# Kernel tuning notes

Hardware: AMD Instinct MI355X
Metric: run time of the kernel (lower is better)

## Reference

```python
"""Hybrid decoder trunk: 4 layers of parallel head-group token mixing + SwiGLU FFN.

Each layer: RMSNorm -> one combined input projection whose columns are split among
four mixers (chunked causal gMLP spatial gating, multi-scale causal pooling,
sliding-window GQA with attention sinks + shared T5 relative bias, stick-breaking
attention) -> per-mixer output RMSNorm -> concat -> one output projection -> residual;
then RMSNorm -> SwiGLU FFN -> residual. Final RMSNorm.

Input  x: (BATCH, SEQ, D_MODEL) float32. Output: (BATCH, SEQ, D_MODEL).
"""
import math
import jax, jax.numpy as jnp
from jax import lax

D_MODEL = 1024
BATCH = 16
SEQ = 2048
DEPTH = 4

HEAD_DIM = 64
N_MIXERS = 4
GROUP_WIDTH = D_MODEL // N_MIXERS
GROUP_HEADS = GROUP_WIDTH // HEAD_DIM
CHUNK = 128
POOL_WINDOWS = (2, 4, 8, 16)
POOL_GROUPS = len(POOL_WINDOWS)
POOL_GROUP_DIM = GROUP_WIDTH // POOL_GROUPS
WINDOW = 128
SWA_Q_HEADS = GROUP_HEADS
SWA_KV_HEADS = 2
SWA_GROUP = SWA_Q_HEADS // SWA_KV_HEADS
SB_HEADS = GROUP_HEADS
SB_BLOCK = 128
N_BUCKETS = 32
MAX_DISTANCE = 128
D_FF = ((8 * D_MODEL // 3 + 255) // 256) * 256
EPS = 1e-6

IN_SIZES = (GROUP_WIDTH, GROUP_WIDTH, GROUP_WIDTH,
            GROUP_WIDTH, SWA_KV_HEADS * HEAD_DIM, SWA_KV_HEADS * HEAD_DIM,
            GROUP_WIDTH, GROUP_WIDTH, GROUP_WIDTH)
D_IN = sum(IN_SIZES)


def _split_points():
    pts, acc = [], 0
    for s in IN_SIZES[:-1]:
        acc += s
        pts.append(acc)
    return pts


def _rmsnorm(x, g):
    xf = x.astype(jnp.float32)
    y = xf * lax.rsqrt(jnp.mean(xf * xf, axis=-1, keepdims=True) + EPS)
    return (y * g.astype(jnp.float32)).astype(x.dtype)


def _layernorm_noaffine(x):
    xf = x.astype(jnp.float32)
    mu = jnp.mean(xf, axis=-1, keepdims=True)
    xc = xf - mu
    y = xc * lax.rsqrt(jnp.mean(xc * xc, axis=-1, keepdims=True) + EPS)
    return y.astype(x.dtype)


def _chunked_sgu(u, v, w_s, b_s):
    """gMLP spatial gating unit inside 128-position chunks, causal.
    u, v: (B,S,GW); w_s: (H,CHUNK,CHUNK); b_s: (H,CHUNK)."""
    B, S, _ = u.shape
    nc = S // CHUNK
    u = jax.nn.gelu(u)
    v = _layernorm_noaffine(jax.nn.gelu(v).reshape(B, nc, CHUNK, GROUP_HEADS, HEAD_DIM))
    causal = jnp.tril(jnp.ones((CHUNK, CHUNK), w_s.dtype))
    w = w_s * causal[None]
    mix = jnp.einsum('hts,bnshd->bnthd', w, v) + b_s.T[None, None, :, :, None]
    return u * mix.reshape(B, S, GROUP_WIDTH)


def _multiscale_pool(p, w_pool, scale):
    """Trailing-window mean (windows 2,4,8,16 per channel group) minus the token,
    per-group linear map, per-channel scale. p: (B,S,GW)."""
    B, S, _ = p.shape
    pg = p.reshape(B, S, POOL_GROUPS, POOL_GROUP_DIM)
    csum = jnp.cumsum(pg.astype(jnp.float32), axis=1)
    csum = jnp.pad(csum, ((0, 0), (1, 0), (0, 0), (0, 0)))
    t = jnp.arange(S)[:, None]
    win = jnp.array(POOL_WINDOWS, jnp.int32)[None, :]
    start = jnp.maximum(t + 1 - win, 0)
    gidx = jnp.arange(POOL_GROUPS)[None, :]
    window_sum = csum[:, 1:] - csum[:, start, gidx]
    count = (t + 1 - start).astype(jnp.float32)
    pooled = window_sum / count[None, :, :, None]
    y = pooled.astype(p.dtype) - pg
    y = jnp.einsum('bsgc,gcd->bsgd', y, w_pool)
    return y.reshape(B, S, GROUP_WIDTH) * scale


def _t5_bucket(dist):
    """Causal T5 bucketing of distance t - s >= 0 into N_BUCKETS log-spaced buckets."""
    max_exact = N_BUCKETS // 2
    df = jnp.maximum(dist, 1).astype(jnp.float32)
    large = max_exact + (jnp.log(df / max_exact) / math.log(MAX_DISTANCE / max_exact)
                         * (N_BUCKETS - max_exact)).astype(jnp.int32)
    large = jnp.minimum(large, N_BUCKETS - 1)
    return jnp.where(dist < max_exact, dist, large)


def _swa_sink_attention(q, k, v, sinks, rel_bias):
    """Sliding-window (128) GQA with per-head sink logits and T5 bias, banded blocks.
    q: (B,S,GW); k,v: (B,S,KV*HD); sinks: (Hq,); rel_bias: (N_BUCKETS,Hq)."""
    B, S, _ = q.shape
    nb = S // WINDOW
    qb = q.reshape(B, nb, WINDOW, SWA_KV_HEADS, SWA_GROUP, HEAD_DIM)
    kb = k.reshape(B, nb, WINDOW, SWA_KV_HEADS, HEAD_DIM)
    vb = v.reshape(B, nb, WINDOW, SWA_KV_HEADS, HEAD_DIM)
    pad = ((0, 0), (1, 0), (0, 0), (0, 0), (0, 0))
    k2 = jnp.concatenate([jnp.pad(kb, pad)[:, :-1], kb], axis=2)
    v2 = jnp.concatenate([jnp.pad(vb, pad)[:, :-1], vb], axis=2)
    logits = jnp.einsum('bnqhgd,bnkhd->bnhgqk', qb, k2,
                        preferred_element_type=jnp.float32) * (HEAD_DIM ** -0.5)
    dist = (jnp.arange(WINDOW)[:, None] + WINDOW) - jnp.arange(2 * WINDOW)[None, :]
    in_window = (dist >= 0) & (dist < WINDOW)
    bias = rel_bias.astype(jnp.float32)[_t5_bucket(jnp.clip(dist, 0, WINDOW - 1))]
    bias = bias.transpose(2, 0, 1).reshape(SWA_KV_HEADS, SWA_GROUP, WINDOW, 2 * WINDOW)
    not_pad = (jnp.arange(nb)[:, None] > 0) | (jnp.arange(2 * WINDOW)[None, :] >= WINDOW)
    mask = in_window[None] & not_pad[:, None, :]
    logits = jnp.where(mask[None, :, None, None], logits + bias, -1e30)
    sink = jnp.broadcast_to(sinks.astype(jnp.float32).reshape(SWA_KV_HEADS, SWA_GROUP, 1, 1),
                            logits.shape[:-1] + (1,))
    probs = jax.nn.softmax(jnp.concatenate([logits, sink], axis=-1), axis=-1)[..., :-1]
    out = jnp.einsum('bnhgqk,bnkhd->bnqhgd', probs.astype(v.dtype), v2)
    return out.reshape(B, S, GROUP_WIDTH)


def _stick_breaking_attention(q, k, v):
    """Strictly causal stick-breaking attention, swept in 128-query blocks.
    A[t,s] = sigmoid(z_ts) * prod_{s<j<t} (1 - sigmoid(z_tj)), in log space.
    q,k,v: (B,S,GW)."""
    B, S, _ = q.shape
    nb = S // SB_BLOCK
    kh = k.reshape(B, S, SB_HEADS, HEAD_DIM)
    vh = v.reshape(B, S, SB_HEADS, HEAD_DIM)
    qb = q.reshape(B, nb, SB_BLOCK, SB_HEADS, HEAD_DIM).transpose(1, 0, 2, 3, 4)
    key_pos = jnp.arange(S)
    scale = HEAD_DIM ** -0.5

    def block(args):
        qblk, n = args
        z = jnp.einsum('bqhd,bkhd->bhqk', qblk, kh,
                       preferred_element_type=jnp.float32) * scale
        q_pos = n * SB_BLOCK + jnp.arange(SB_BLOCK)
        causal = key_pos[None, :] < q_pos[:, None]
        log_1m = jnp.where(causal, jax.nn.log_sigmoid(-z), 0.0)
        tail = lax.cumsum(log_1m, axis=3, reverse=True) - log_1m
        w = jnp.where(causal, jnp.exp(jax.nn.log_sigmoid(z) + tail), 0.0)
        return jnp.einsum('bhqk,bkhd->bqhd', w.astype(v.dtype), vh)

    out = lax.map(block, (qb, jnp.arange(nb)))
    return out.transpose(1, 0, 2, 3, 4).reshape(B, S, GROUP_WIDTH)


def setup_inputs(seed: int = 0) -> dict:
    key = jax.random.key(seed)
    ks = jax.random.split(key, 16)
    f32 = jnp.float32
    nrm = lambda k, shape, s: jax.random.normal(k, shape, f32) * s
    return {
        "x": jax.random.normal(ks[0], (BATCH, SEQ, D_MODEL), f32),
        "w_in": nrm(ks[1], (DEPTH, D_MODEL, D_IN), D_MODEL ** -0.5),
        "w_out": nrm(ks[2], (DEPTH, D_MODEL, D_MODEL), D_MODEL ** -0.5),
        "sgu_w": nrm(ks[3], (DEPTH, GROUP_HEADS, CHUNK, CHUNK), CHUNK ** -0.5),
        "sgu_b": 1.0 + nrm(ks[4], (DEPTH, GROUP_HEADS, CHUNK), 0.02),
        "pool_w": nrm(ks[5], (DEPTH, POOL_GROUPS, POOL_GROUP_DIM, POOL_GROUP_DIM), POOL_GROUP_DIM ** -0.5),
        "pool_scale": 1.0 + nrm(ks[6], (DEPTH, GROUP_WIDTH), 0.02),
        "swa_sinks": nrm(ks[7], (DEPTH, SWA_Q_HEADS), 1.0),
        "rel_bias": nrm(ks[8], (N_BUCKETS, SWA_Q_HEADS), 0.5),
        "mix_out_gain": 1.0 + nrm(ks[9], (DEPTH, D_MODEL), 0.02),
        "norm_mix": 1.0 + nrm(ks[10], (DEPTH, D_MODEL), 0.02),
        "norm_ffn": 1.0 + nrm(ks[11], (DEPTH, D_MODEL), 0.02),
        "w_gate_up": nrm(ks[12], (DEPTH, D_MODEL, 2 * D_FF), D_MODEL ** -0.5),
        "w_down": nrm(ks[13], (DEPTH, D_FF, D_MODEL), D_FF ** -0.5),
        "norm_final": 1.0 + nrm(ks[14], (D_MODEL,), 0.02),
    }


def reference(x, w_in, w_out, sgu_w, sgu_b, pool_w, pool_scale, swa_sinks, rel_bias,
              mix_out_gain, norm_mix, norm_ffn, w_gate_up, w_down, norm_final):
    B, S, _ = x.shape
    splits = _split_points()
    for l in range(DEPTH):
        h = _rmsnorm(x, norm_mix[l])
        proj = h @ w_in[l]
        a_u, a_v, b_in, c_q, c_k, c_v, d_q, d_k, d_v = jnp.split(proj, splits, axis=-1)
        y_a = _chunked_sgu(a_u, a_v, sgu_w[l], sgu_b[l])
        y_b = _multiscale_pool(b_in, pool_w[l], pool_scale[l])
        y_c = _swa_sink_attention(c_q, c_k, c_v, swa_sinks[l], rel_bias)
        y_d = _stick_breaking_attention(d_q, d_k, d_v)
        ycat = jnp.stack([y_a, y_b, y_c, y_d], axis=2)
        ycat = _rmsnorm(ycat, mix_out_gain[l].reshape(N_MIXERS, GROUP_WIDTH))
        x = x + ycat.reshape(B, S, D_MODEL) @ w_out[l]
        h = _rmsnorm(x, norm_ffn[l])
        gate, up = jnp.split(h @ w_gate_up[l], 2, axis=-1)
        x = x + (jax.nn.silu(gate) * up) @ w_down[l]
    return _rmsnorm(x, norm_final)
```

## Files before the change

### kernel.hip

```cpp
#include <hip/hip_runtime.h>
#include <hip/hip_cooperative_groups.h>
#include <cstdio>
#include <cstdint>
namespace cg = cooperative_groups;
namespace pg8 {
#define PG8_LAS __attribute__((address_space(3)))
typedef unsigned short bf16_t;
typedef short bf16x8 __attribute__((ext_vector_type(8)));
typedef float f32x4 __attribute__((ext_vector_type(4)));
typedef unsigned u32x4 __attribute__((ext_vector_type(4)));
constexpr int BM = 256, BK = 64, HALF = 128, HTB = HALF * BK * 2  , STAGE_BYTES = 8 * HTB, NXCD = 8, WGM = 8;

__host__ __device__ __forceinline__ int lds_byte(int r, int c) { const int st = (r >> 4) * 2 + (c >> 5), rr = r & 15, cc = c & 31, ob = rr * 64 + cc * 2; return st * 1024 + (ob ^ (((ob >> 9) & 1) << 5)); }
__host__ __device__ __forceinline__ void stage_rc(int b, int& R, int& C) { const int st = b / 1024, sb = b % 1024, swz = sb ^ (((sb >> 9) & 1) << 5); R = (st >> 1) * 16 + swz / 64; C = (st & 1) * 32 + (swz % 64) / 2; }
__host__ __device__ __forceinline__ int perm32(int rho) { const int n = rho >> 4, i = rho & 15; return 8 * (i >> 2) + 4 * n + (i & 3); }

struct Unit { int pm, pn; };
struct Gemm { const bf16_t* A; const bf16_t* Bt; int M, N, K; };

struct StaticOrder {
    int nM, nN, nwg, G, c;
    __host__ __device__ void init(int M, int N, int G_, int c_) { nM = M / BM; nN = N / BM; nwg = nM * nN; G = G_; c = c_; }
    __host__ __device__ bool next(int i, Unit& u) const {
        const long L = (long)i * G + c; if (L >= nwg) return false;
// ... 241 lines not shown
        if (xin32) {
#pragma unroll
            for (int ai = 0; ai < 2; ++ai)
#pragma unroll
                for (int m = 0; m < 4; ++m) { const int row = row0 + ai * HALF + m * 16; const size_t off = (size_t)row * DM + col0; float q = 0.f;
#pragma unroll
                    for (int bj = 0; bj < 2; ++bj) { const f32x4 r0 = *(const f32x4*)(xin32 + off + bj * HALF), r1 = *(const f32x4*)(xin32 + off + bj * HALF + 4);
                        const f32x4 v0 = r0 + acc[ai][bj][m][0], v1 = r1 + acc[ai][bj][m][1];
                        q += ssq4(v0) + ssq4(v1);
                        u32x4 w; w.x = pk2(v0[0], v0[1]); w.y = pk2(v0[2], v0[3]); w.z = pk2(v1[0], v1[1]); w.w = pk2(v1[2], v1[3]); st16(xb + off + bj * HALF, w); }
                    q += __shfl_xor(q, 16); q += __shfl_xor(q, 32);
                    if (fq == 0) P[(ai * HALF + wr * 64 + m * 16 + fr) * 4 + wc] = q;
                    if (m & 1) CFENCE(); }
        } else {
#pragma unroll
            for (int ai = 0; ai < 2; ++ai) {
                u32x4 rr[4][2];
#pragma unroll
                for (int m = 0; m < 4; ++m)
#pragma unroll
                    for (int bj = 0; bj < 2; ++bj) rr[m][bj] = *(const u32x4*)(xb + (size_t)(row0 + ai * HALF + m * 16) * DM + col0 + bj * HALF);
#pragma unroll
                for (int m = 0; m < 4; ++m) { const int row = row0 + ai * HALF + m * 16; const size_t off = (size_t)row * DM + col0; float q = 0.f;
#pragma unroll
                    for (int bj = 0; bj < 2; ++bj) { const u32x4 t = rr[m][bj];
                        const f32x4 r0 = (f32x4){bflo(t.x), bfhi(t.x), bflo(t.y), bfhi(t.y)}, r1 = (f32x4){bflo(t.z), bfhi(t.z), bflo(t.w), bfhi(t.w)};
                        const f32x4 v0 = r0 + acc[ai][bj][m][0], v1 = r1 + acc[ai][bj][m][1];
                        q += ssq4(v0) + ssq4(v1);
                        if (xout32) { st16(xout32 + off + bj * HALF, __builtin_bit_cast(u32x4, v0)); st16(xout32 + off + bj * HALF + 4, __builtin_bit_cast(u32x4, v1)); }
                        else { u32x4 w; w.x = pk2(v0[0], v0[1]); w.y = pk2(v0[2], v0[3]); w.z = pk2(v1[0], v1[1]); w.w = pk2(v1[2], v1[3]); st16(xb + off + bj * HALF, w); } }
                    q += __shfl_xor(q, 16); q += __shfl_xor(q, 32);
                    if (fq == 0) P[(ai * HALF + wr * 64 + m * 16 + fr) * 4 + wc] = q; }
                CFENCE(); }
        }
        asm volatile("s_waitcnt lgkmcnt(0)" ::: "memory"); __builtin_amdgcn_s_barrier(); asm volatile("" ::: "memory");
        const int t = wr * 256 + wc * 64 + fq * 16 + fr;
        if (t < 256) { const f32x4 pp = *(const LAS f32x4*)(P + t * 4); ss[(size_t)(u.pm * BM + t) * 4 + u.pn] = (pp.x + pp.y) + (pp.z + pp.w); }
    }
};
}

__device__ __forceinline__ void transpose_item(const float* W, int K, int N, bf16_t* WT, const float* gain, int mode, LAS float* scr, int item, int lane) {
    const int nblk = N / 32, kb = item / nblk, nb = item % nblk, k0 = 64 * kb, n0 = 32 * nb;
    const int c = lane & 7;
    f32x4 g0 = {1.f, 1.f, 1.f, 1.f}, g1 = {1.f, 1.f, 1.f, 1.f};
    if (gain) { g0 = *(const f32x4*)(gain + k0 + 8 * c); g1 = *(const f32x4*)(gain + k0 + 8 * c + 4); }
    const float* src = W + (size_t)(k0 + (lane >> 5)) * N + n0 + (lane & 31);
    float v[32];
#pragma unroll
    for (int i = 0; i < 32; ++i) v[i] = __builtin_nontemporal_load(src + (size_t)(2 * i) * N);
#pragma unroll
    for (int i = 0; i < 32; ++i) scr[(2 * i + (lane >> 5)) * 33 + (lane & 31)] = v[i];
    LDSWAIT();
#pragma unroll
    for (int j = 0; j < 4; ++j) { const int n = (lane >> 3) + 8 * j, gn = n0 + n; const LAS float* s = scr + (8 * c) * 33 + n;
        float cs = 1.0f; int row = gn;
        if (mode == 1) { if ((gn >= 768 && gn < 1024) || (gn >= 1280 && gn < 1536)) cs = 0.125f; }
        if (mode == 2) { const int jj = gn < DFF ? gn : gn - DFF; row = 256 * (jj >> 7) + (jj & 127) + (gn < DFF ? 0 : 128); }
        u32x4 o; o.x = pk2(s[0 * 33] * g0[0] * cs, s[1 * 33] * g0[1] * cs); o.y = pk2(s[2 * 33] * g0[2] * cs, s[3 * 33] * g0[3] * cs); o.z = pk2(s[4 * 33] * g1[0] * cs, s[5 * 33] * g1[1] * cs); o.w = pk2(s[6 * 33] * g1[2] * cs, s[7 * 33] * g1[3] * cs);
        *(u32x4*)(WT + (size_t)row * K + k0 + 8 * c) = o; }
    LDSWAIT();
}
__device__ __forceinline__ float wave_sum(float v) {
#pragma unroll
    for (int o = 1; o < 64; o <<= 1) v += __shfl_xor(v, o);
    return v;
}

struct Params {
    const float *x, *w_in, *w_out, *sgu_w, *sgu_b, *pool_w, *pool_scale, *swa_sinks, *rel_bias, *mix_out_gain, *norm_mix, *norm_ffn, *w_gate_up, *w_down, *norm_final;
    float* out; unsigned char* ws;
};


__device__ __forceinline__ void st4(bf16_t* p, const f32x4 y) { u32x2 o; o.x = pk2(y[0], y[1]); o.y = pk2(y[2], y[3]); *(u32x2*)p = o; }
#define VMWAIT() asm volatile("s_waitcnt vmcnt(0)" ::: "memory")
typedef short v4i16_t __attribute__((ext_vector_type(4)));
__device__ __forceinline__ bf16x8 tr_frag(const LAS bf16_t* p, int rows4) {
    const v4i16_t lo = __builtin_amdgcn_ds_read_tr16_b64_v4i16((LAS v4i16_t*)p);
    const v4i16_t hi = __builtin_amdgcn_ds_read_tr16_b64_v4i16((LAS v4i16_t*)(p + rows4));
    return (bf16x8){lo[0], lo[1], lo[2], lo[3], hi[0], hi[1], hi[2], hi[3]};
}

__device__ __forceinline__ void mixer_A(LAS unsigned char* L, const bf16_t* proj, const bf16_t* sguw, const float* sgub, bf16_t* ycat, int b, int ch, int tid, int lane, int w) {
    constexpr int VS = 264;
    LAS bf16_t* VL = (LAS bf16_t*)L;
    const size_t row0 = (size_t)b * SEQ + ch * 128;
    const int c = lane & 15, q = lane >> 4, wv = tid >> 6;
    const int nks = (w >> 1) + 1;
    const size_t trow = row0 + 16 * wv + c;
    const bf16_t* wbase = sguw + (size_t)(16 * wv + c) * 128 + 8 * q;
    const bf16_t* urow = proj + trow * DIN + 4 * q;
    bf16x8 bw[4][4]; u32x2 uu[4][4]; float bias[4];
#pragma unroll
    for (int h = 0; h < 4; ++h) { bias[h] = sgub[h * 128 + 16 * wv + c];
#pragma unroll
        for (int ks = 0; ks < 4; ++ks) if (ks < nks) bw[h][ks] = *(const bf16x8*)(wbase + h * 128 * 128 + 32 * ks);
#pragma unroll
        for (int n = 0; n < 4; ++n) uu[h][n] = *(const u32x2*)(urow + h * 64 + 16 * n); }
    {
        const int tok = tid >> 2, h = tid & 3;
        const bf16_t* src = proj + (row0 + tok) * DIN + 256 + h * 64;
        float v[64]; float s = 0.f;
#pragma unroll
        for (int i = 0; i < 8; ++i) { const u32x4 t = *(const u32x4*)(src + 8 * i);
            v[8 * i + 0] = bflo(t.x); v[8 * i + 1] = bfhi(t.x); v[8 * i + 2] = bflo(t.y); v[8 * i + 3] = bfhi(t.y); v[8 * i + 4] = bflo(t.z); v[8 * i + 5] = bfhi(t.z); v[8 * i + 6] = bflo(t.w); v[8 * i + 7] = bfhi(t.w); }
#pragma unroll
        for (int i = 0; i < 64; ++i) s += v[i];
        const float mean = s * (1.0f / 64.0f); float s2 = 0.f;
#pragma unroll
        for (int i = 0; i < 64; ++i) { v[i] -= mean; s2 += v[i] * v[i]; }
        const float rstd = rsqrtf(s2 * (1.0f / 64.0f) + EPS);
        LAS bf16_t* dst = VL + tok * VS + h * 64;
#pragma unroll
        for (int i = 0; i < 8; ++i) { u32x4 o; o.x = pk2(v[8 * i + 0] * rstd, v[8 * i + 1] * rstd); o.y = pk2(v[8 * i + 2] * rstd, v[8 * i + 3] * rstd); o.z = pk2(v[8 * i + 4] * rstd, v[8 * i + 5] * rstd); o.w = pk2(v[8 * i + 6] * rstd, v[8 * i + 7] * rstd);
            *(LAS u32x4*)(dst + 8 * i) = o; }
    }
    __syncthreads();
    const LAS bf16_t* vbase = VL + (8 * q + (c >> 2)) * VS + 4 * (c & 3);
    f32x4 yv[4][4]; float ssq = 0.f;
#pragma unroll
    for (int h = 0; h < 4; ++h) {
#pragma unroll
        for (int n = 0; n < 4; ++n) yv[h][n] = (f32x4){0.f, 0.f, 0.f, 0.f};
#pragma unroll
        for (int ks = 0; ks < 4; ++ks) if (ks < nks) {
#pragma unroll
            for (int n = 0; n < 4; ++n) { const bf16x8 a = tr_frag(vbase + 32 * ks * VS + h * 64 + 16 * n, 4 * VS); yv[h][n] = MFMA16(a, bw[h][ks], yv[h][n]); }
        }
#pragma unroll
        for (int n = 0; n < 4; ++n) { const u32x2 u2 = uu[h][n];
            f32x4 y; y[0] = bflo(u2.x) * (yv[h][n][0] + bias[h]); y[1] = bfhi(u2.x) * (yv[h][n][1] + bias[h]); y[2] = bflo(u2.y) * (yv[h][n][2] + bias[h]); y[3] = bfhi(u2.y) * (yv[h][n][3] + bias[h]);
            yv[h][n] = y; ssq += ssq4(y); }
    }
    ssq += __shfl_xor(ssq, 16); ssq += __shfl_xor(ssq, 32);
    const float rs = rsqrtf(ssq * (1.0f / 256.0f) + EPS);
    bf16_t* yrow = ycat + trow * DM + 0 + 4 * q;
#pragma unroll
    for (int h = 0; h < 4; ++h)
#pragma unroll
        for (int n = 0; n < 4; ++n) st4(yrow + h * 64 + 16 * n, yv[h][n] * rs);
}

__device__ __forceinline__ void mixer_B(LAS unsigned char* L, const bf16_t* proj, const bf16_t* pwt, const float* pscale, bf16_t* ycat, int b, int ch, int tid, int lane, int w) {
    constexpr int YS = 264;
    LAS bf16_t* PL = (LAS bf16_t*)L;
    LAS bf16_t* Y = (LAS bf16_t*)(L + 76032);
    const size_t row0 = (size_t)b * SEQ + ch * 128;
    const int c = lane & 15, q = lane >> 4, wv = tid >> 6;
    const bf16_t* pbase = pwt + (size_t)c * 64 + 8 * q;
    bf16x8 pw[4][4][2];
#pragma unroll
    for (int g = 0; g < 4; ++g)
#pragma unroll
        for (int n = 0; n < 4; ++n)
#pragma unroll
            for (int ks = 0; ks < 2; ++ks) pw[g][n][ks] = *(const bf16x8*)(pbase + (g * 64 + 16 * n) * 64 + 32 * ks);
    {
        u32x4 t[9];
#pragma unroll
        for (int i = 0; i < 9; ++i) { const int id = tid + 512 * i, r = id >> 5, cc = id & 31; t[i] = (u32x4){0u, 0u, 0u, 0u};
            if (id < 143 * 32 && (ch > 0 || r >= 15)) t[i] = *(const u32x4*)(proj + (row0 - 15 + r) * DIN + 512 + 8 * cc); }
#pragma unroll
        for (int i = 0; i < 9; ++i) { const int id = tid + 512 * i, r = id >> 5, cc = id & 31; if (id < 143 * 32) *(LAS u32x4*)(PL + r * YS + 8 * cc) = t[i]; }
    }
    __syncthreads();
    {
        const int cc = tid & 31, t0 = (tid >> 5) * 8; const int win = 2 << (cc >> 3);
        const LAS bf16_t* col = PL + 15 * YS + 8 * cc;
        float S[8];
#pragma unroll
        for (int e = 0; e < 8; ++e) S[e] = 0.f;
#pragma unroll 1
        for (int j = 0; j < win; ++j) { const u32x4 t = *(const LAS u32x4*)(col + (t0 - j) * YS);
            S[0] += bflo(t.x); S[1] += bfhi(t.x); S[2] += bflo(t.y); S[3] += bfhi(t.y); S[4] += bflo(t.z); S[5] += bfhi(t.z); S[6] += bflo(t.w); S[7] += bfhi(t.w); }
#pragma unroll
        for (int i = 0; i < 8; ++i) { const int t = t0 + i; const u32x4 pt = *(const LAS u32x4*)(col + t * YS);
            const float p0 = bflo(pt.x), p1 = bfhi(pt.x), p2 = bflo(pt.y), p3 = bfhi(pt.y), p4 = bflo(pt.z), p5 = bfhi(pt.z), p6 = bflo(pt.w), p7 = bfhi(pt.w);
            if (i > 0) { const u32x4 po = *(const LAS u32x4*)(col + (t - win) * YS);
                S[0] += p0 - bflo(po.x); S[1] += p1 - bfhi(po.x); S[2] += p2 - bflo(po.y); S[3] += p3 - bfhi(po.y); S[4] += p4 - bflo(po.z); S[5] += p5 - bfhi(po.z); S[6] += p6 - bflo(po.w); S[7] += p7 - bfhi(po.w); }
            const int tseq = ch * 128 + t; const int cnt = (tseq + 1 < win) ? (tseq + 1) : win; const float inv = 1.0f / (float)cnt;
            u32x4 o; o.x = pk2(S[0] * inv - p0, S[1] * inv - p1); o.y = pk2(S[2] * inv - p2, S[3] * inv - p3); o.z = pk2(S[4] * inv - p4, S[5] * inv - p5); o.w = pk2(S[6] * inv - p6, S[7] * inv - p7);
            *(LAS u32x4*)(Y + t * YS + 8 * cc) = o; }
    }
    __syncthreads();
    const size_t trow = row0 + 16 * wv + c; float ssq = 0.f;
    const LAS bf16_t* ybase = Y + (16 * wv + c) * YS + 8 * q;
    f32x4 yv[4][4];
#pragma unroll
    for (int g = 0; g < 4; ++g) {
#pragma unroll
        for (int n = 0; n < 4; ++n) yv[g][n] = (f32x4){0.f, 0.f, 0.f, 0.f};
#pragma unroll
        for (int ks = 0; ks < 2; ++ks) { const bf16x8 bfrag = *(const LAS bf16x8*)(ybase + g * 64 + 32 * ks);
#pragma unroll
            for (int n = 0; n < 4; ++n) yv[g][n] = MFMA16(pw[g][n][ks], bfrag, yv[g][n]); }
#pragma unroll
        for (int n = 0; n < 4; ++n) { const f32x4 sc = *(const f32x4*)(pscale + g * 64 + 16 * n + 4 * q); yv[g][n] = yv[g][n] * sc; ssq += ssq4(yv[g][n]); }
    }
    ssq += __shfl_xor(ssq, 16); ssq += __shfl_xor(ssq, 32);
    const float rs = rsqrtf(ssq * (1.0f / 256.0f) + EPS);
    bf16_t* yrow = ycat + trow * DM + 256 + 4 * q;
#pragma unroll
    for (int g = 0; g < 4; ++g)
#pragma unroll
        for (int n = 0; n < 4; ++n) st4(yrow + g * 64 + 16 * n, yv[g][n] * rs);
}

__device__ __forceinline__ bf16x8 tr_frag_perm(const LAS bf16_t* p, int rows16) {
    const v4i16_t lo = __builtin_amdgcn_ds_read_tr16_b64_v4i16((LAS v4i16_t*)p);
    const v4i16_t hi = __builtin_amdgcn_ds_read_tr16_b64_v4i16((LAS v4i16_t*)(p + rows16));
    return (bf16x8){lo[0], lo[1], lo[2], lo[3], hi[0], hi[1], hi[2], hi[3]};
}
__device__ __forceinline__ bf16x8 pack8(const f32x4 a, const f32x4 b) { u32x4 o; o.x = pk2(a[0], a[1]); o.y = pk2(a[2], a[3]); o.z = pk2(b[0], b[1]); o.w = pk2(b[2], b[3]); return __builtin_bit_cast(bf16x8, o); }

__device__ __forceinline__ void mixer_C(LAS unsigned char* L, const bf16_t* proj, const float* sinks, const float* rel_bias, bf16_t* ycat, int b, int qb, int tid, int lane, int w) {
    constexpr int KS = 144;
    const int wv = tid >> 6;
    LAS bf16_t* KL = (LAS bf16_t*)L;
    LAS bf16_t* VL = (LAS bf16_t*)(L + 73728);
    LAS float* BT = (LAS float*)(L + 152064);
    const size_t row0 = (size_t)b * SEQ + qb * 128;
    const int c = lane & 15, q = lane >> 4;
    const size_t trow = row0 + 16 * wv + c;
    {
        const int skey = tid >> 1, shalf = tid & 1; const bool okk = (qb > 0) || (skey >= 128);
        const bf16_t* ksrc = proj + (row0 - 128 + skey) * DIN + 1024 + shalf * 64;
        u32x4 kr[8], vr[8];
#pragma unroll
        for (int i = 0; i < 8; ++i) { kr[i] = (u32x4){0u, 0u, 0u, 0u}; vr[i] = (u32x4){0u, 0u, 0u, 0u}; if (okk) { kr[i] = *(const u32x4*)(ksrc + 8 * i); vr[i] = *(const u32x4*)(ksrc + 128 + 8 * i); } }
        { const int j = tid >> 7, dist = tid & 127; int bucket = dist;
          if (dist >= 16) { const int lg = 16 + (int)(__logf((float)dist * (1.0f / 16.0f)) / 2.0794415416798357f * 16.0f); bucket = lg < 31 ? lg : 31; }
          BT[j * 128 + dist] = rel_bias[bucket * 4 + j];
          if (tid < 288) *(LAS u32x4*)(VL + 256 * KS + 8 * tid) = (u32x4){0u, 0u, 0u, 0u}; }
#pragma unroll
        for (int i = 0; i < 8; ++i) { *(LAS u32x4*)(KL + skey * KS + shalf * 64 + 8 * i) = kr[i]; *(LAS u32x4*)(VL + skey * KS + shalf * 64 + 8 * i) = vr[i]; }
    }
    bf16x8 qf[4][2];
#pragma unroll
    for (int j = 0; j < 4; ++j)
#pragma unroll
        for (int ks = 0; ks < 2; ++ks) qf[j][ks] = *(const bf16x8*)(proj + trow * DIN + 768 + j * 64 + 32 * ks + 8 * q);
    __syncthreads();
    const LAS bf16_t* kbase = KL + (16 * wv + c) * KS + 8 * q;
    const LAS bf16_t* vbase = VL + (16 * wv + 4 * q + (c >> 2)) * KS + 4 * (c & 3);
    f32x4 yv[4][4]; float ssq = 0.f;
#pragma unroll
    for (int j = 0; j < 4; ++j) { const int kvh = j >> 1;
        f32x4 z[9];
#pragma unroll
        for (int kti = 0; kti < 9; ++kti) { z[kti] = (f32x4){0.f, 0.f, 0.f, 0.f};
#pragma unroll
            for (int ks = 0; ks < 2; ++ks) { const bf16x8 a = *(const LAS bf16x8*)(kbase + 16 * kti * KS + kvh * 64 + 32 * ks); z[kti] = MFMA16(a, qf[j][ks], z[kti]); } }
        const float sink = sinks[j]; const LAS float* bt = BT + j * 128;
        int zz; asm volatile("v_mov_b32 %0, 0" : "=v"(zz));
        const int cz = c + zz; const int klo = (qb > 0) ? (cz + 1) : max(cz + 1, 128 - 16 * w), khi = cz + 128;
        float mx = sink;
#pragma unroll
        for (int kti = 0; kti < 9; ++kti)
#pragma unroll
            for (int r = 0; r < 4; ++r) { const int kl = 16 * kti + 4 * q + r; const int dist = 128 + cz - kl; const bool valid = (unsigned)(kl - klo) <= (unsigned)(khi - klo);
                const float bb = bt[dist & 127]; const float v = valid ? (z[kti][r] + bb) : -1e30f; z[kti][r] = v; mx = fmaxf(mx, v); }
        mx = fmaxf(mx, __shfl_xor(mx, 16)); mx = fmaxf(mx, __shfl_xor(mx, 32));
        float sum = 0.f;
#pragma unroll
        for (int kti = 0; kti < 9; ++kti)
#pragma unroll
            for (int r = 0; r < 4; ++r) { const float p = (z[kti][r] > -1e29f) ? fexp(z[kti][r] - mx) : 0.f; z[kti][r] = p; sum += p; }
        sum += __shfl_xor(sum, 16); sum += __shfl_xor(sum, 32);
        const float inv = 1.0f / (sum + fexp(sink - mx));
#pragma unroll
        for (int n = 0; n < 4; ++n) yv[j][n] = (f32x4){0.f, 0.f, 0.f, 0.f};
#pragma unroll
        for (int ks = 0; ks < 5; ++ks) { const f32x4 zero4 = {0.f, 0.f, 0.f, 0.f};
            const bf16x8 bfrag = pack8(z[2 * ks] * inv, (ks < 4) ? (z[(ks < 4) ? 2 * ks + 1 : 0] * inv) : zero4);
#pragma unroll
            for (int n = 0; n < 4; ++n) { const bf16x8 a = tr_frag_perm(vbase + 32 * ks * KS + kvh * 64 + 16 * n, 16 * KS); yv[j][n] = MFMA16(a, bfrag, yv[j][n]); } }
#pragma unroll
        for (int n = 0; n < 4; ++n) ssq += ssq4(yv[j][n]);
    }
    ssq += __shfl_xor(ssq, 16); ssq += __shfl_xor(ssq, 32);
    const float rs = rsqrtf(ssq * (1.0f / 256.0f) + EPS);
    bf16_t* yrow = ycat + trow * DM + 512 + 4 * q;
#pragma unroll
    for (int j = 0; j < 4; ++j)
#pragma unroll
        for (int n = 0; n < 4; ++n) st4(yrow + j * 64 + 16 * n, yv[j][n] * rs);
}

#ifndef D_CUT
#define D_CUT 2.0e-9f
#endif
__device__ __forceinline__ void mixer_D(LAS unsigned char* L, const bf16_t* proj, bf16_t* ycat, int b, int qb64, int tid, int lane, int w) {
    constexpr int KS = 272;
    constexpr int TILE = 64 * KS;
    const int wv = tid >> 6;
    LAS bf16_t* KL = (LAS bf16_t*)L;
    LAS bf16_t* VL = (LAS bf16_t*)(L + 69632);
    LAS float* RED = (LAS float*)(L + 139264);
    volatile LAS unsigned* FLG = (volatile LAS unsigned*)(L + 139776);
    const int rg = wv & 3, hp = wv >> 2, c = lane & 15, q = lane >> 4;
    const size_t seq0 = (size_t)b * SEQ; const size_t trow = seq0 + qb64 * 64 + 16 * rg + c;
    const int skey = tid >> 3, spart = tid & 7;
    const bf16_t* ksrc0 = proj + (seq0 + skey) * DIN + 1536 + spart * 32;
    LAS bf16_t* kdst = KL + skey * KS + spart * 32;
    LAS bf16_t* vdst = VL + skey * KS + spart * 32;
    u32x4 kr[4], vr[4];
    { const bf16_t* ksrc = ksrc0 + (size_t)qb64 * 64 * DIN;
#pragma unroll
        for (int i = 0; i < 4; ++i) { kr[i] = *(const u32x4*)(ksrc + 8 * i); vr[i] = *(const u32x4*)(ksrc + 256 + 8 * i); } }
    bf16x8 qf[2][2];
#pragma unroll
    for (int hh = 0; hh < 2; ++hh)
// ... 172 lines not shown
    __syncthreads();
}

#ifndef REP_SYNC
#define REP_SYNC 1
#endif
#define GSYNC() do { for (int _r = 0; _r < REP_SYNC; ++_r) xcd_barrier(xbar); } while (0)
__global__ void __launch_bounds__(NTHR, 2) fwd_megakernel(Params p) {
    extern __shared__ __attribute__((aligned(16))) unsigned char lds[];
    cg::grid_group grid = cg::this_grid();
    LAS unsigned char* L = (LAS unsigned char*)lds;
    const int tid = threadIdx.x, lane = tid & 63, wave = __builtin_amdgcn_readfirstlane(tid >> 6);
    const int G = gridDim.x, bx = blockIdx.x;
    unsigned char* ws = p.ws;
    bf16_t* Win_t = (bf16_t*)(ws + WS_WIN); bf16_t* Wout_t = (bf16_t*)(ws + WS_WOUT); bf16_t* Wgu_t = (bf16_t*)(ws + WS_WGU); bf16_t* Wdn_t = (bf16_t*)(ws + WS_WDN);
    bf16_t* SGUW = (bf16_t*)(ws + WS_SGUW); bf16_t* PWT = (bf16_t*)(ws + WS_PWT); float* SSQ = (float*)(ws + WS_SS);
    bf16_t* XB = (bf16_t*)(ws + WS_XB); bf16_t* PROJ = (bf16_t*)(ws + WS_PROJ); bf16_t* YCAT = (bf16_t*)(ws + WS_YCAT); bf16_t* HID = (bf16_t*)(ws + WS_HID);

    volatile LAS unsigned* xst = (volatile LAS unsigned*)(L + LDS_BYTES - 16);
    if (tid < 4) xst[tid] = 0u;
    unsigned* barw = (unsigned*)(ws + WS_BAR);
    if (bx == 0) for (int i = tid; i < XCD_BAR_WORDS; i += NTHR) __hip_atomic_store(barw + i, 0u, __ATOMIC_RELAXED, __HIP_MEMORY_SCOPE_AGENT);
#ifndef REP_P0
#define REP_P0 1
#endif
    for (int rep0 = 0; rep0 < REP_P0; ++rep0) {
        LAS float* scr = (LAS float*)(L + wave * 16384);
        const int gw = bx * 8 + wave, NGW = G * 8;
        constexpr int I_IN = (DM / 64) * (DIN / 32), I_OUT = (DM / 64) * (DM / 32), I_GU = (DM / 64) * (2 * DFF / 32), I_DN = (DFF / 64) * (DM / 32), I_L = I_IN + I_OUT + I_GU + I_DN;
        for (int it = gw; it < DEPTH * I_L; it += NGW) {
            const int l = it / I_L; int r = it % I_L;
            if (r < I_IN) { transpose_item(p.w_in + (size_t)l * DM * DIN, DM, DIN, Win_t + (size_t)l * DIN * DM, p.norm_mix + l * DM, 1, scr, r, lane); continue; } r -= I_IN;
            if (r < I_OUT) { transpose_item(p.w_out + (size_t)l * DM * DM, DM, DM, Wout_t + (size_t)l * DM * DM, p.mix_out_gain + l * DM, 0, scr, r, lane); continue; } r -= I_OUT;
            if (r < I_GU) { transpose_item(p.w_gate_up + (size_t)l * DM * 2 * DFF, DM, 2 * DFF, Wgu_t + (size_t)l * 2 * DFF * DM, p.norm_ffn + l * DM, 2, scr, r, lane); continue; } r -= I_GU;
            transpose_item(p.w_down + (size_t)l * DFF * DM, DFF, DM, Wdn_t + (size_t)l * DM * DFF, nullptr, 0, scr, r, lane);
        }
        for (int m = 2 * gw; m < M; m += 2 * NGW) {
            const f32x4* xr = (const f32x4*)(p.x + (size_t)m * DM) + lane; u32x2* o8 = (u32x2*)(XB + (size_t)m * DM) + lane; f32x4 v[2][4];
#pragma unroll
            for (int r = 0; r < 2; ++r)
#pragma unroll
                for (int j = 0; j < 4; ++j) v[r][j] = __builtin_nontemporal_load(xr + r * 256 + 64 * j);
#pragma unroll
            for (int r = 0; r < 2; ++r) { float s = 0.f;
#pragma unroll
                for (int j = 0; j < 4; ++j) { const f32x4 t = v[r][j]; s += ssq4(t); u32x2 o; o.x = pk2(t.x, t.y); o.y = pk2(t.z, t.w); o8[r * 256 + 64 * j] = o; }
                s = wave_sum(s);
                if (lane < 4) SSQ[(size_t)(m + r) * 4 + lane] = (lane == 0) ? s : 0.f; }
        }
        const int gt = bx * NTHR + tid, NGT = G * NTHR;
        for (int e = gt; e < DEPTH * 4 * 128 * 128 / 8; e += NGT) { const int s0 = (e & 15) * 8, t = (e >> 4) & 127; const float* src = p.sgu_w + (size_t)e * 8;
            const f32x4 a = *(const f32x4*)src, bq = *(const f32x4*)(src + 4); float v[8] = {a.x, a.y, a.z, a.w, bq.x, bq.y, bq.z, bq.w};
#pragma unroll
            for (int i = 0; i < 8; ++i) v[i] = (s0 + i <= t) ? v[i] : 0.f;
            u32x4 o; o.x = pk2(v[0], v[1]); o.y = pk2(v[2], v[3]); o.z = pk2(v[4], v[5]); o.w = pk2(v[6], v[7]); *(u32x4*)(SGUW + (size_t)e * 8) = o; }
        for (int e = gt; e < DEPTH * 4 * 64 * 64; e += NGT) { const int cc = e & 63, d = (e >> 6) & 63, lg = e >> 12; PWT[e] = f2bf(p.pool_w[((size_t)lg * 64 + cc) * 64 + d]); }
    }
    grid.sync();
    const XcdBarrier xbar = xcd_barrier_post(barw, xst);

    for (int l = 0; l < DEPTH; ++l) {
#ifndef REP_P1
#define REP_P1 1
#endif
#ifndef NO_P1
        for (int rep = 0; rep < REP_P1; ++rep) { int zk; asm volatile("s_mov_b32 %0, 0" : "=s"(zk)); pg8::Gemm g{XB, Win_t + (size_t)l * DIN * DM, M, DIN, DM + zk}; pg8::StaticOrder S; S.init(M, DIN, G + zk, bx); LAS float* RT = (LAS float*)(L + 135168); if (tid == 0) ((volatile LAS int*)(RT + 256))[0] = -1; __syncthreads(); pg8::EpiIn E{PROJ, SSQ, RT};
          pg8::gemm_phase<pg8::EpiIn, pg8::StaticOrder, true, true>(L, g, S, E, zk); }
#endif
        GSYNC();
#ifndef REP_MIX
#define REP_MIX 1
#endif
#ifndef REP_D
#define REP_D 1
#endif
        for (int rep = 0; rep < REP_MIX; ++rep)
        for (int u0 = bx; u0 < 256; u0 += G) {
            const int u = (G == 256) ? (((u0 & 7) << 5) | (u0 >> 3)) : u0; const int b = u >> 4, ch = u & 15;
            __syncthreads();
#ifndef REP_A
#define REP_A 1
#endif
#ifndef NO_A
            for (int rp = 0; rp < REP_A; ++rp) { __syncthreads(); int zt; asm volatile("v_mov_b32 %0, 0" : "=v"(zt)); const int t2 = tid + zt; mixer_A(L, PROJ, SGUW + (size_t)l * 4 * 128 * 128, p.sgu_b + l * 4 * 128, YCAT, b, ch, t2, t2 & 63, __builtin_amdgcn_readfirstlane(t2 >> 6)); }
#endif
            __syncthreads();
#ifndef REP_B
#define REP_B 1
#endif
#ifndef NO_B
            for (int rp = 0; rp < REP_B; ++rp) { __syncthreads(); int zt; asm volatile("v_mov_b32 %0, 0" : "=v"(zt)); const int t2 = tid + zt; mixer_B(L, PROJ, PWT + (size_t)l * 4 * 64 * 64, p.pool_scale + l * 256, YCAT, b, ch, t2, t2 & 63, __builtin_amdgcn_readfirstlane(t2 >> 6)); }
#endif
            __syncthreads();
#ifndef REP_C
#define REP_C 1
#endif
#ifndef NO_C
            for (int rp = 0; rp < REP_C; ++rp) { __syncthreads(); int zt; asm volatile("v_mov_b32 %0, 0" : "=v"(zt)); const int t2 = tid + zt; mixer_C(L, PROJ, p.swa_sinks + l * 4, p.rel_bias, YCAT, b, ch, t2, t2 & 63, __builtin_amdgcn_readfirstlane(t2 >> 6)); }
#endif
            __syncthreads();
#ifndef NO_D
#pragma unroll 1
            for (int hf = 0; hf < 2 * REP_D; ++hf) { int zt; asm volatile("v_mov_b32 %0, 0" : "=v"(zt)); const int t2 = tid + zt; mixer_D(L, PROJ, YCAT, b, (hf & 1) ? 31 - ch : ch, t2, t2 & 63, __builtin_amdgcn_readfirstlane(t2 >> 6)); __syncthreads(); }
#endif
        }
        GSYNC();
#ifndef NO_P3
        { int zk; asm volatile("s_mov_b32 %0, 0" : "=s"(zk)); pg8::Gemm g{YCAT, Wout_t + (size_t)l * DM * DM, M, DM, DM + zk}; pg8::StaticOrder S; S.init(M, DM, G + zk, bx); pg8::EpiRes E{l == 0 ? p.x : nullptr, nullptr, XB, SSQ, (LAS float*)(L + 131072)};
          pg8::gemm_phase<pg8::EpiRes, pg8::StaticOrder, true, true>(L, g, S, E, zk); }
#endif
        GSYNC();
#ifndef REP_P4
#define REP_P4 1
#endif
#ifndef NO_P4
        for (int rep = 0; rep < REP_P4; ++rep) { int zk; asm volatile("s_mov_b32 %0, 0" : "=s"(zk)); pg8::Gemm g{XB, Wgu_t + (size_t)l * 2 * DFF * DM, M, 2 * DFF, DM + zk}; pg8::StaticOrder S; S.init(M, 2 * DFF, G + zk, bx); LAS float* RT = (LAS float*)(L + 135168); if (tid == 0) ((volatile LAS int*)(RT + 256))[0] = -1; __syncthreads(); pg8::EpiGU E{HID, SSQ, RT};
          pg8::gemm_phase<pg8::EpiGU, pg8::StaticOrder, true, true>(L, g, S, E, zk); }
#endif
        GSYNC();
#ifndef NO_P5
        { int zk; asm volatile("s_mov_b32 %0, 0" : "=s"(zk)); pg8::Gemm g{HID, Wdn_t + (size_t)l * DM * DFF, M, DM, DFF + zk}; pg8::StaticOrder S; S.init(M, DM, G + zk, bx); pg8::EpiRes E{nullptr, l == DEPTH - 1 ? p.out : nullptr, XB, SSQ, (LAS float*)(L + 131072)};
          pg8::gemm_phase<pg8::EpiRes, pg8::StaticOrder, true, true>(L, g, S, E, zk); }
#endif
        GSYNC();
    }
    {
        const int gw = bx * 8 + wave, NGW = G * 8;
        const f32x4* gr = (const f32x4*)p.norm_final + lane; f32x4 gg[4];
#pragma unroll
        for (int j = 0; j < 4; ++j) gg[j] = gr[64 * j];
        for (int m = 2 * gw; m < M; m += 2 * NGW) {
            f32x4* xr = (f32x4*)(p.out + (size_t)m * DM) + lane; f32x4 v[2][4]; float rs[2];
#pragma unroll
            for (int r = 0; r < 2; ++r) { rs[r] = rstd_of(SSQ, m + r);
#pragma unroll
                for (int j = 0; j < 4; ++j) v[r][j] = xr[r * 256 + 64 * j]; }
#pragma unroll
            for (int r = 0; r < 2; ++r)
#pragma unroll
                for (int j = 0; j < 4; ++j) __builtin_nontemporal_store(v[r][j] * rs[r] * gg[j], xr + r * 256 + 64 * j); }
    }
}

extern "C" void kernel_launch(void* const* d_in, const int* in_sizes, int n_in, void* d_out, int out_size, void* d_ws, size_t ws_size, hipStream_t stream) {
    static int grid_blocks = 0;
    if (grid_blocks == 0) {
        if (n_in != 15 || in_sizes[0] != M * DM || out_size != M * DM || ws_size < WS_END) { fprintf(stderr, "kernel_launch: unexpected shapes (n_in %d, in0 %d, out %d, ws %zu)\n", n_in, n_in > 0 ? in_sizes[0] : -1, out_size, ws_size); grid_blocks = -1; return; }
        int dev = 0, cus = 0, per_cu = 0;
        hipGetDevice(&dev); hipDeviceGetAttribute(&cus, hipDeviceAttributeMultiprocessorCount, dev);
        if (hipFuncSetAttribute((const void*)fwd_megakernel, hipFuncAttributeMaxDynamicSharedMemorySize, LDS_BYTES) != hipSuccess) { fprintf(stderr, "kernel_launch: hipFuncSetAttribute failed\n"); }
        if (hipOccupancyMaxActiveBlocksPerMultiprocessor(&per_cu, (const void*)fwd_megakernel, NTHR, LDS_BYTES) != hipSuccess || per_cu < 1) { fprintf(stderr, "kernel_launch: occupancy query says %d\n", per_cu); per_cu = 1; }
        (void)hipGetLastError();
        grid_blocks = cus * 1;
        if (grid_blocks <= 0) grid_blocks = 256;
    }
    if (grid_blocks < 0) return;
    Params p{};
    p.x = (const float*)d_in[0]; p.w_in = (const float*)d_in[1]; p.w_out = (const float*)d_in[2]; p.sgu_w = (const float*)d_in[3]; p.sgu_b = (const float*)d_in[4];
    p.pool_w = (const float*)d_in[5]; p.pool_scale = (const float*)d_in[6]; p.swa_sinks = (const float*)d_in[7]; p.rel_bias = (const float*)d_in[8]; p.mix_out_gain = (const float*)d_in[9];
    p.norm_mix = (const float*)d_in[10]; p.norm_ffn = (const float*)d_in[11]; p.w_gate_up = (const float*)d_in[12]; p.w_down = (const float*)d_in[13]; p.norm_final = (const float*)d_in[14];
    p.out = (float*)d_out; p.ws = (unsigned char*)d_ws;
    void* args[] = {&p};
    hipError_t e = hipLaunchCooperativeKernel((const void*)fwd_megakernel, dim3(grid_blocks), dim3(NTHR), args, LDS_BYTES, stream);
    if (e != hipSuccess) fprintf(stderr, "cooperative launch failed: %s (grid %d)\n", hipGetErrorString(e), grid_blocks);
}
```

Baseline: 3.370 ms.

## Prefetch next mixer's global tiles into registers during the previous mixer

The global loads of mixer B's pooling input are now issued inside mixer A after its LDS barrier, and mixer C's K/V loads are issued inside mixer B. This overlaps global memory latency with the previous mixer's MFMA compute. To free registers for the in-flight data, mixer B no longer preloads its pooling weights into registers and instead reads them from global memory inside the MFMA loop. The catch is higher register pressure and extra weight reloads, which could lower occupancy or introduce stalls.

Measured after the change: 3.346 ms (median of 3 runs). Within noise of the previous version (-0.7%).

```diff
diff --git a/kernel.hip b/kernel.hip
--- a/kernel.hip
+++ b/kernel.hip
@@ -347,7 +347,21 @@
     return (bf16x8){lo[0], lo[1], lo[2], lo[3], hi[0], hi[1], hi[2], hi[3]};
 }
 
-__device__ __forceinline__ void mixer_A(LAS unsigned char* L, const bf16_t* proj, const bf16_t* sguw, const float* sgub, bf16_t* ycat, int b, int ch, int tid, int lane, int w) {
+__device__ __forceinline__ void b_issue(const bf16_t* proj, int b, int ch, int tid, u32x4 (&t)[9]) {
+    const size_t row0 = (size_t)b * SEQ + ch * 128;
+#pragma unroll
+    for (int i = 0; i < 9; ++i) { const int id = tid + 512 * i, r = id >> 5, cc = id & 31; t[i] = (u32x4){0u, 0u, 0u, 0u};
+        if (id < 143 * 32 && (ch > 0 || r >= 15)) t[i] = *(const u32x4*)(proj + (row0 - 15 + r) * DIN + 512 + 8 * cc); }
+}
+__device__ __forceinline__ void c_issue(const bf16_t* proj, int b, int qb, int tid, u32x4 (&kr)[8], u32x4 (&vr)[8]) {
+    const size_t row0 = (size_t)b * SEQ + qb * 128;
+    const int skey = tid >> 1, shalf = tid & 1; const bool okk = (qb > 0) || (skey >= 128);
+    const bf16_t* ksrc = proj + (row0 - 128 + skey) * DIN + 1024 + shalf * 64;
+#pragma unroll
+    for (int i = 0; i < 8; ++i) { kr[i] = (u32x4){0u, 0u, 0u, 0u}; vr[i] = (u32x4){0u, 0u, 0u, 0u}; if (okk) { kr[i] = *(const u32x4*)(ksrc + 8 * i); vr[i] = *(const u32x4*)(ksrc + 128 + 8 * i); } }
+}
+
+__device__ __forceinline__ void mixer_A(LAS unsigned char* L, const bf16_t* proj, const bf16_t* sguw, const float* sgub, bf16_t* ycat, int b, int ch, int tid, int lane, int w, u32x4 (&bt)[9]) {
     constexpr int VS = 264;
     LAS bf16_t* VL = (LAS bf16_t*)L;
     const size_t row0 = (size_t)b * SEQ + ch * 128;
@@ -382,6 +396,7 @@
             *(LAS u32x4*)(dst + 8 * i) = o; }
     }
     __syncthreads();
+    b_issue(proj, b, ch, tid, bt);
     const LAS bf16_t* vbase = VL + (8 * q + (c >> 2)) * VS + 4 * (c & 3);
     f32x4 yv[4][4]; float ssq = 0.f;
 #pragma unroll
@@ -407,28 +422,18 @@
         for (int n = 0; n < 4; ++n) st4(yrow + h * 64 + 16 * n, yv[h][n] * rs);
 }
 
-__device__ __forceinline__ void mixer_B(LAS unsigned char* L, const bf16_t* proj, const bf16_t* pwt, const float* pscale, bf16_t* ycat, int b, int ch, int tid, int lane, int w) {
+__device__ __forceinline__ void mixer_B(LAS unsigned char* L, const bf16_t* proj, const bf16_t* pwt, const float* pscale, bf16_t* ycat, int b, int ch, int tid, int lane, int w, u32x4 (&t)[9], u32x4 (&ckr)[8], u32x4 (&cvr)[8]) {
     constexpr int YS = 264;
     LAS bf16_t* PL = (LAS bf16_t*)L;
     LAS bf16_t* Y = (LAS bf16_t*)(L + 76032);
     const size_t row0 = (size_t)b * SEQ + ch * 128;
     const int c = lane & 15, q = lane >> 4, wv = tid >> 6;
     const bf16_t* pbase = pwt + (size_t)c * 64 + 8 * q;
-    bf16x8 pw[4][4][2];
-#pragma unroll
-    for (int g = 0; g < 4; ++g)
-#pragma unroll
-        for (int n = 0; n < 4; ++n)
-#pragma unroll
-            for (int ks = 0; ks < 2; ++ks) pw[g][n][ks] = *(const bf16x8*)(pbase + (g * 64 + 16 * n) * 64 + 32 * ks);
     {
-        u32x4 t[9];
-#pragma unroll
-        for (int i = 0; i < 9; ++i) { const int id = tid + 512 * i, r = id >> 5, cc = id & 31; t[i] = (u32x4){0u, 0u, 0u, 0u};
-            if (id < 143 * 32 && (ch > 0 || r >= 15)) t[i] = *(const u32x4*)(proj + (row0 - 15 + r) * DIN + 512 + 8 * cc); }
 #pragma unroll
         for (int i = 0; i < 9; ++i) { const int id = tid + 512 * i, r = id >> 5, cc = id & 31; if (id < 143 * 32) *(LAS u32x4*)(PL + r * YS + 8 * cc) = t[i]; }
     }
+    c_issue(proj, b, ch, tid, ckr, cvr);
     __syncthreads();
     {
         const int cc = tid & 31, t0 = (tid >> 5) * 8; const int win = 2 << (cc >> 3);
@@ -459,7 +464,8 @@
 #pragma unroll
         for (int ks = 0; ks < 2; ++ks) { const bf16x8 bfrag = *(const LAS bf16x8*)(ybase + g * 64 + 32 * ks);
 #pragma unroll
-            for (int n = 0; n < 4; ++n) yv[g][n] = MFMA16(pw[g][n][ks], bfrag, yv[g][n]); }
+            for (int n = 0; n < 4; ++n) { const bf16x8 a = *(const bf16x8*)(pbase + (g * 64 + 16 * n) * 64 + 32 * ks); yv[g][n] = MFMA16(a, bfrag, yv[g][n]); } }
+        CFENCE();
 #pragma unroll
         for (int n = 0; n < 4; ++n) { const f32x4 sc = *(const f32x4*)(pscale + g * 64 + 16 * n + 4 * q); yv[g][n] = yv[g][n] * sc; ssq += ssq4(yv[g][n]); }
     }
@@ -479,7 +485,7 @@
 }
 __device__ __forceinline__ bf16x8 pack8(const f32x4 a, const f32x4 b) { u32x4 o; o.x = pk2(a[0], a[1]); o.y = pk2(a[2], a[3]); o.z = pk2(b[0], b[1]); o.w = pk2(b[2], b[3]); return __builtin_bit_cast(bf16x8, o); }
 
-__device__ __forceinline__ void mixer_C(LAS unsigned char* L, const bf16_t* proj, const float* sinks, const float* rel_bias, bf16_t* ycat, int b, int qb, int tid, int lane, int w) {
+__device__ __forceinline__ void mixer_C(LAS unsigned char* L, const bf16_t* proj, const float* sinks, const float* rel_bias, bf16_t* ycat, int b, int qb, int tid, int lane, int w, u32x4 (&kr)[8], u32x4 (&vr)[8]) {
     constexpr int KS = 144;
     const int wv = tid >> 6;
     LAS bf16_t* KL = (LAS bf16_t*)L;
@@ -489,11 +495,7 @@
     const int c = lane & 15, q = lane >> 4;
     const size_t trow = row0 + 16 * wv + c;
     {
-        const int skey = tid >> 1, shalf = tid & 1; const bool okk = (qb > 0) || (skey >= 128);
-        const bf16_t* ksrc = proj + (row0 - 128 + skey) * DIN + 1024 + shalf * 64;
-        u32x4 kr[8], vr[8];
-#pragma unroll
-        for (int i = 0; i < 8; ++i) { kr[i] = (u32x4){0u, 0u, 0u, 0u}; vr[i] = (u32x4){0u, 0u, 0u, 0u}; if (okk) { kr[i] = *(const u32x4*)(ksrc + 8 * i); vr[i] = *(const u32x4*)(ksrc + 128 + 8 * i); } }
+        const int skey = tid >> 1, shalf = tid & 1;
         { const int j = tid >> 7, dist = tid & 127; int bucket = dist;
           if (dist >= 16) { const int lg = 16 + (int)(__logf((float)dist * (1.0f / 16.0f)) / 2.0794415416798357f * 16.0f); bucket = lg < 31 ? lg : 31; }
           BT[j * 128 + dist] = rel_bias[bucket * 4 + j];
@@ -832,21 +834,22 @@
 #define REP_A 1
 #endif
 #ifndef NO_A
-            for (int rp = 0; rp < REP_A; ++rp) { __syncthreads(); int zt; asm volatile("v_mov_b32 %0, 0" : "=v"(zt)); const int t2 = tid + zt; mixer_A(L, PROJ, SGUW + (size_t)l * 4 * 128 * 128, p.sgu_b + l * 4 * 128, YCAT, b, ch, t2, t2 & 63, __builtin_amdgcn_readfirstlane(t2 >> 6)); }
+            u32x4 bt[9], ckr[8], cvr[8];
+            for (int rp = 0; rp < REP_A; ++rp) { __syncthreads(); int zt; asm volatile("v_mov_b32 %0, 0" : "=v"(zt)); const int t2 = tid + zt; mixer_A(L, PROJ, SGUW + (size_t)l * 4 * 128 * 128, p.sgu_b + l * 4 * 128, YCAT, b, ch, t2, t2 & 63, __builtin_amdgcn_readfirstlane(t2 >> 6), bt); }
 #endif
             __syncthreads();
 #ifndef REP_B
 #define REP_B 1
 #endif
 #ifndef NO_B
-            for (int rp = 0; rp < REP_B; ++rp) { __syncthreads(); int zt; asm volatile("v_mov_b32 %0, 0" : "=v"(zt)); const int t2 = tid + zt; mixer_B(L, PROJ, PWT + (size_t)l * 4 * 64 * 64, p.pool_scale + l * 256, YCAT, b, ch, t2, t2 & 63, __builtin_amdgcn_readfirstlane(t2 >> 6)); }
+            for (int rp = 0; rp < REP_B; ++rp) { __syncthreads(); int zt; asm volatile("v_mov_b32 %0, 0" : "=v"(zt)); const int t2 = tid + zt; mixer_B(L, PROJ, PWT + (size_t)l * 4 * 64 * 64, p.pool_scale + l * 256, YCAT, b, ch, t2, t2 & 63, __builtin_amdgcn_readfirstlane(t2 >> 6), bt, ckr, cvr); }
 #endif
             __syncthreads();
 #ifndef REP_C
 #define REP_C 1
 #endif
 #ifndef NO_C
-            for (int rp = 0; rp < REP_C; ++rp) { __syncthreads(); int zt; asm volatile("v_mov_b32 %0, 0" : "=v"(zt)); const int t2 = tid + zt; mixer_C(L, PROJ, p.swa_sinks + l * 4, p.rel_bias, YCAT, b, ch, t2, t2 & 63, __builtin_amdgcn_readfirstlane(t2 >> 6)); }
+            for (int rp = 0; rp < REP_C; ++rp) { __syncthreads(); int zt; asm volatile("v_mov_b32 %0, 0" : "=v"(zt)); const int t2 = tid + zt; mixer_C(L, PROJ, p.swa_sinks + l * 4, p.rel_bias, YCAT, b, ch, t2, t2 & 63, __builtin_amdgcn_readfirstlane(t2 >> 6), ckr, cvr); }
 #endif
             __syncthreads();
 #ifndef NO_D
```
